# Optimization experiments

Hardware: AMD Instinct MI355X
Metric: run time of the kernel (lower is better)

Reference implementation:

```python
import math
import jax, jax.numpy as jnp
from jax import lax
import numpy as np

D_MODEL = 1024
BATCH = 8
SEQ = 8192
DEPTH = 1

GRID_W = 64
CTX_LEN = 256
DA_HEADS = 8
DA_DH = 64
DA_DV = 2 * DA_DH
Q_BLOCK = 128
GLA_HEADS = 4
GLA_DK = D_MODEL // (2 * GLA_HEADS)
GLA_DV = D_MODEL // GLA_HEADS
GLA_GATE_RANK = 16
GLA_GATE_NORM = 16.0
GLA_CHUNK = 64
D_FF = 4 * D_MODEL
ROPE_THETA = 10000.0
ROPE_AXIS_DIM = DA_DH // 2
N_BRANCH = 2
N_MOD = 6
EPS = 1e-6
IN_WIDTHS = (DA_HEADS * 2 * DA_DH,
             DA_HEADS * 2 * DA_DH,
             DA_HEADS * DA_DV,
             GLA_HEADS * GLA_DK,
             GLA_HEADS * GLA_DK,
             GLA_HEADS * GLA_DV,
             2 * GLA_GATE_RANK,
             GLA_HEADS * GLA_DV,
             N_BRANCH * D_MODEL)
D_IN = sum(IN_WIDTHS)


def rms_norm(x, gain):
    xf = x.astype(jnp.float32)
    y = xf * lax.rsqrt(jnp.mean(xf * xf, axis=-1, keepdims=True) + EPS)
    return (y * gain.astype(jnp.float32)).astype(x.dtype)


def modulate(x, shift, scale):
    return x * (1.0 + scale) + shift


def axial_angles(T):
    rows = T // GRID_W
    r, col = jnp.meshgrid(jnp.arange(rows), jnp.arange(GRID_W), indexing='ij')
    inv = ROPE_THETA ** (-jnp.arange(0, ROPE_AXIS_DIM, 2, dtype=jnp.float32) / ROPE_AXIS_DIM)
    ang_r = r.reshape(-1, 1).astype(jnp.float32) * inv
    ang_c = col.reshape(-1, 1).astype(jnp.float32) * inv
    return ang_r, ang_c


def rotate_half_pairs(x, ang):
    cos = jnp.cos(ang)[:, None, None, :].astype(x.dtype)
    sin = jnp.sin(ang)[:, None, None, :].astype(x.dtype)
    x1, x2 = jnp.split(x, 2, axis=-1)
    return jnp.concatenate([x1 * cos - x2 * sin, x2 * cos + x1 * sin], axis=-1)


def axial_rope(x, ang_r, ang_c):
    return jnp.concatenate([rotate_half_pairs(x[..., :ROPE_AXIS_DIM], ang_r),
                            rotate_half_pairs(x[..., ROPE_AXIS_DIM:], ang_c)], axis=-1)


def diff_attend(q, k, v, lam):
    B, Tq = q.shape[:2]
    nblk = Tq // Q_BLOCK
    qb = q.reshape(B, nblk, Q_BLOCK, DA_HEADS, 2, DA_DH).swapaxes(0, 1)
    scale = DA_DH ** -0.5

    def block(qi):
        s = jnp.einsum('bqhcd,bkhcd->bhcqk', qi, k).astype(jnp.float32) * scale
        p = jax.nn.softmax(s, axis=-1)
        p = p[:, :, 0] - lam * p[:, :, 1]
        return jnp.einsum('bhqk,bkhe->bqhe', p.astype(v.dtype), v)

    o = lax.map(block, qb)
    return o.swapaxes(0, 1).reshape(B, Tq, DA_HEADS, DA_DV)


def gla_chunk_scan(q, k, v, g, state):
    B, H, T, _ = q.shape
    dv = v.shape[-1]
    n = T // GLA_CHUNK

    def chunks(a):
        return jnp.moveaxis(a.astype(jnp.float32).reshape(B, H, n, GLA_CHUNK, a.shape[-1]), 2, 0)

    tri = jnp.tril(jnp.ones((GLA_CHUNK, GLA_CHUNK), dtype=bool))[:, :, None]

    def step(S, inp):
        qc, kc, vc, gc = inp
        b = jnp.cumsum(gc, axis=2)
        o_inter = jnp.einsum('bhik,bhkv->bhiv', qc * jnp.exp(b), S)
        diff = b[:, :, :, None, :] - b[:, :, None, :, :]
        decay = jnp.where(tri, jnp.exp(jnp.where(tri, diff, 0.0)), 0.0)
        A = jnp.einsum('bhik,bhjk,bhijk->bhij', qc, kc, decay)
        o_intra = jnp.einsum('bhij,bhjv->bhiv', A, vc)
        b_last = b[:, :, -1:]
        S = jnp.exp(b_last)[:, :, 0, :, None] * S + jnp.einsum(
            'bhjk,bhjv->bhkv', kc * jnp.exp(b_last - b), vc)
        return S, o_inter + o_intra

    S, o = lax.scan(step, state.astype(jnp.float32), (chunks(q), chunks(k), chunks(v), chunks(g)))
    return jnp.moveaxis(o, 0, 2).reshape(B, H, T, dv), S


def gla_final_state(k, v, g):
    b = jnp.cumsum(g.astype(jnp.float32), axis=2)
    w = jnp.exp(b[:, :, -1:] - b)
    return jnp.einsum('bhtk,bhtv->bhkv', k.astype(jnp.float32) * w, v.astype(jnp.float32))


def flip_t(a):
    return jnp.flip(a, axis=2)


def gla_bidir(q, k, v, g_f, g_b, S_f, S_b):
    o_f, _ = gla_chunk_scan(q, k, v, g_f, S_f)
    o_b, _ = gla_chunk_scan(flip_t(q), flip_t(k), flip_t(v), flip_t(g_b), S_b)
    return o_f + flip_t(o_b)


def project(h, w_in, w_gate_up, b_gate_up):
    B, T = h.shape[:2]
    parts = jnp.split(h @ w_in, np.cumsum(IN_WIDTHS)[:-1].tolist(), axis=-1)
    da_q, da_k, da_v, gq, gk, gv, g_low, g_out, merge = parts
    da_q = da_q.reshape(B, T, DA_HEADS, 2, DA_DH)
    da_k = da_k.reshape(B, T, DA_HEADS, 2, DA_DH)
    da_v = da_v.reshape(B, T, DA_HEADS, DA_DV)

    def heads(a, d):
        return a.reshape(B, T, GLA_HEADS, d).transpose(0, 2, 1, 3)

    gq = heads(gq, GLA_DK) * (GLA_DK ** -0.5)
    gk = heads(gk, GLA_DK)
    gv = heads(gv, GLA_DV)
    gate = jnp.einsum('btzr,zrk->btzk', g_low.reshape(B, T, 2, GLA_GATE_RANK), w_gate_up) + b_gate_up
    gate = jax.nn.log_sigmoid(gate.astype(jnp.float32)) / GLA_GATE_NORM
    g_f = heads(gate[:, :, 0], GLA_DK)
    g_b = heads(gate[:, :, 1], GLA_DK)
    return da_q, da_k, da_v, gq, gk, gv, g_f, g_b, g_out, merge


def finish_and_merge(o_da, o_gla, g_out, merge, p, lam_init):
    B, T = o_da.shape[:2]
    y_da = (rms_norm(o_da, p['da_head_norm']) * (1.0 - lam_init)).reshape(B, T, DA_HEADS * DA_DV)
    o_gla = jnp.swapaxes(o_gla, 1, 2).astype(g_out.dtype)
    y_gla = (rms_norm(o_gla, p['gla_head_norm'])
             * jax.nn.silu(g_out.reshape(B, T, GLA_HEADS, GLA_DV))).reshape(B, T, GLA_HEADS * GLA_DV)
    gates = jax.nn.sigmoid(merge).reshape(B, T, N_BRANCH, D_MODEL)
    y = gates[:, :, 0] * (y_da @ p['w_branch_da']) + gates[:, :, 1] * (y_gla @ p['w_branch_gla'])
    return y @ p['w_out']


def sq_relu_mlp(h, w_ff1, w_ff2):
    return jnp.square(jax.nn.relu(h @ w_ff1)) @ w_ff2


def trunk_layer(x, ctx, mod_lat, mod_ctx, p, layer_idx, update_ctx):
    T = x.shape[1]
    lam_init = 0.8 - 0.6 * math.exp(-0.3 * layer_idx)
    f32 = jnp.float32
    lam = (jnp.exp(jnp.sum(p['lambda_q1'].astype(f32) * p['lambda_k1'].astype(f32)))
           - jnp.exp(jnp.sum(p['lambda_q2'].astype(f32) * p['lambda_k2'].astype(f32))) + lam_init)
    sh1, sc1, gt1, sh2, sc2, gt2 = jnp.split(mod_lat, N_MOD, axis=-1)
    csh1, csc1, cgt1, csh2, csc2, cgt2 = jnp.split(mod_ctx, N_MOD, axis=-1)

    h = modulate(rms_norm(x, p['pre_norm1']), sh1, sc1)
    hc = modulate(rms_norm(ctx, p['pre_norm1']), csh1, csc1)
    da_q, da_k, da_v, gq, gk, gv, g_f, g_b, g_out, merge = project(h, p['w_in'], p['w_gate_up'], p['b_gate_up'])
    cda_q, cda_k, cda_v, cgq, cgk, cgv, cg_f, cg_b, cg_out, cmerge = project(hc, p['w_in'], p['w_gate_up'], p['b_gate_up'])

    ang_r, ang_c = axial_angles(T)
    q_lat = axial_rope(da_q, ang_r, ang_c)
    k_lat = axial_rope(da_k, ang_r, ang_c)
    k_all = jnp.concatenate([k_lat, cda_k], axis=1)
    v_all = jnp.concatenate([da_v, cda_v], axis=1)
    o_da = diff_attend(q_lat, k_all, v_all, lam)

    S_f = gla_final_state(cgk, cgv, cg_f)
    S_b = gla_final_state(flip_t(cgk), flip_t(cgv), flip_t(cg_b))
    o_gla = gla_bidir(gq, gk, gv, g_f, g_b, S_f, S_b)

    y = finish_and_merge(o_da, o_gla, g_out, merge, p, lam_init)
    x_new = x + gt1 * rms_norm(y, p['post_norm1'])

    h2 = modulate(rms_norm(x_new, p['pre_norm2']), sh2, sc2)
    x_new = x_new + gt2 * rms_norm(sq_relu_mlp(h2, p['w_ff1'], p['w_ff2']), p['post_norm2'])

    if update_ctx:
        o_da_c = diff_attend(cda_q, cda_k, cda_v, lam)
        zero_state = jnp.zeros_like(S_f)
        o_gla_c = gla_bidir(cgq, cgk, cgv, cg_f, cg_b, zero_state, zero_state)
        yc = finish_and_merge(o_da_c, o_gla_c, cg_out, cmerge, p, lam_init)
        ctx = ctx + cgt1 * rms_norm(yc, p['post_norm1'])
        hc2 = modulate(rms_norm(ctx, p['pre_norm2']), csh2, csc2)
        ctx = ctx + cgt2 * rms_norm(sq_relu_mlp(hc2, p['w_ff1'], p['w_ff2']), p['post_norm2'])
    return x_new, ctx


def setup_inputs(seed: int = 0) -> dict:
    key = jax.random.key(seed)
    ks = jax.random.split(key, 26)
    D = D_MODEL
    nrm = jax.random.normal
    f32 = jnp.float32

    def gain(k, d):
        return 1.0 + 0.05 * nrm(k, (DEPTH, d), f32)

    return {
        'x': nrm(ks[0], (BATCH, SEQ, D), f32),
        'c': nrm(ks[1], (BATCH, D), f32),
        'ctx': nrm(ks[2], (BATCH, CTX_LEN, D), f32),
        'c_ctx': nrm(ks[3], (D,), f32),
        'w_mod': nrm(ks[4], (DEPTH, D, N_MOD * D), f32) * (0.5 * D ** -0.5),
        'b_mod': 0.01 * nrm(ks[5], (DEPTH, N_MOD * D), f32),
        'pre_norm1': gain(ks[6], D),
        'w_in': nrm(ks[7], (DEPTH, D, D_IN), f32) * D ** -0.5,
        'w_gate_up': nrm(ks[8], (DEPTH, 2, GLA_GATE_RANK, GLA_HEADS * GLA_DK), f32) * GLA_GATE_RANK ** -0.5,
        'b_gate_up': 0.1 * nrm(ks[9], (DEPTH, 2, GLA_HEADS * GLA_DK), f32),
        'lambda_q1': 0.1 * nrm(ks[10], (DEPTH, DA_DH), f32),
        'lambda_k1': 0.1 * nrm(ks[11], (DEPTH, DA_DH), f32),
        'lambda_q2': 0.1 * nrm(ks[12], (DEPTH, DA_DH), f32),
        'lambda_k2': 0.1 * nrm(ks[13], (DEPTH, DA_DH), f32),
        'da_head_norm': gain(ks[14], DA_DV),
        'gla_head_norm': gain(ks[15], GLA_DV),
        'w_branch_da': nrm(ks[16], (DEPTH, DA_HEADS * DA_DV, D), f32) * (DA_HEADS * DA_DV) ** -0.5,
        'w_branch_gla': nrm(ks[17], (DEPTH, GLA_HEADS * GLA_DV, D), f32) * (GLA_HEADS * GLA_DV) ** -0.5,
        'w_out': nrm(ks[18], (DEPTH, D, D), f32) * D ** -0.5,
        'post_norm1': gain(ks[19], D),
        'pre_norm2': gain(ks[20], D),
        'w_ff1': nrm(ks[21], (DEPTH, D, D_FF), f32) * D ** -0.5,
        'w_ff2': nrm(ks[22], (DEPTH, D_FF, D), f32) * D_FF ** -0.5,
        'post_norm2': gain(ks[23], D),
    }


def reference(x, c, ctx, c_ctx, w_mod, b_mod, pre_norm1, w_in, w_gate_up, b_gate_up,
              lambda_q1, lambda_k1, lambda_q2, lambda_k2, da_head_norm, gla_head_norm,
              w_branch_da, w_branch_gla, w_out, post_norm1, pre_norm2, w_ff1, w_ff2, post_norm2):
    for layer in range(DEPTH):
        mod_lat = (jax.nn.silu(c) @ w_mod[layer] + b_mod[layer])[:, None, :]
        mod_ctx = (jax.nn.silu(c_ctx) @ w_mod[layer] + b_mod[layer])[None, None, :]
        p = {
            'pre_norm1': pre_norm1[layer], 'w_in': w_in[layer],
            'w_gate_up': w_gate_up[layer], 'b_gate_up': b_gate_up[layer],
            'lambda_q1': lambda_q1[layer], 'lambda_k1': lambda_k1[layer],
            'lambda_q2': lambda_q2[layer], 'lambda_k2': lambda_k2[layer],
            'da_head_norm': da_head_norm[layer], 'gla_head_norm': gla_head_norm[layer],
            'w_branch_da': w_branch_da[layer], 'w_branch_gla': w_branch_gla[layer],
            'w_out': w_out[layer], 'post_norm1': post_norm1[layer],
            'pre_norm2': pre_norm2[layer], 'w_ff1': w_ff1[layer], 'w_ff2': w_ff2[layer],
            'post_norm2': post_norm2[layer],
        }
        x, ctx = trunk_layer(x, ctx, mod_lat, mod_ctx, p, layer, layer + 1 < DEPTH)
    return x
```

## Files before the change

kernel.hip:

```cpp
#include <hip/hip_runtime.h>
#include <hip/hip_cooperative_groups.h>
#include <cstdio>
namespace cg = cooperative_groups;

typedef unsigned short bf16_t;
typedef short bf16x8 __attribute__((ext_vector_type(8)));
typedef float f32x16 __attribute__((ext_vector_type(16)));
typedef float f32x4 __attribute__((ext_vector_type(4)));
typedef float f32x2 __attribute__((ext_vector_type(2)));
typedef __bf16 bf2_t __attribute__((ext_vector_type(2)));
typedef _Float16 h4_t __attribute__((ext_vector_type(4)));

#define DI __device__ __forceinline__
#define MFMA32(a, b, c) __builtin_amdgcn_mfma_f32_32x32x16_bf16((a), (b), (c), 0, 0, 0)

constexpr int NT = 512;
constexpr int TLAT = 8192, NB = 8, NLAT = 65536, NROW = 67584, TKV = 8448;
constexpr float EPS = 1e-6f;
constexpr size_t MiB = 1048576;
constexpr size_t OFF_WIN = 0;
constexpr size_t OFF_WDA = OFF_WIN + 8448ull * 1024 * 2;
constexpr size_t OFF_WGLA = OFF_WDA + 2 * MiB;
constexpr size_t OFF_WOUT = OFF_WGLA + 2 * MiB;
constexpr size_t OFF_WFF1 = OFF_WOUT + 2 * MiB;
// ... 344 lines not shown
            bf16_t* dst = (isq ? gq : gk) + (size_t)row * 512 + c;
#pragma unroll
            for (int ni = 0; ni < 4; ++ni) {
                uint2 u; u.x = pk2(v[ni][0] * scl, v[ni][1] * scl); u.y = pk2(v[ni][2] * scl, v[ni][3] * scl);
                *(uint2*)(dst + 16 * ni + 4 * q) = u;
            }
        } else if (cb < 5120) {
        } else if (cb < 6144) {
            if (!lat) return;
            bf16_t* dst = sg + (size_t)row * 1024 + (cb - 5120);
#pragma unroll
            for (int ni = 0; ni < 4; ++ni) {
                float s[4];
#pragma unroll
                for (int j = 0; j < 4; ++j) { const float xx = v[ni][j]; s[j] = xx * sigmoidf_(xx); }
                uint2 u; u.x = pk2(s[0], s[1]); u.y = pk2(s[2], s[3]);
                *(uint2*)(dst + 16 * ni + 4 * q) = u;
            }
        } else if (cb < 8192) {
            if (!lat) return;
            bf16_t* dst = mg + (size_t)row * 2048 + (cb - 6144);
#pragma unroll
            for (int ni = 0; ni < 4; ++ni) {
                uint2 u; u.x = pk2(sigmoidf_(v[ni][0]), sigmoidf_(v[ni][1])); u.y = pk2(sigmoidf_(v[ni][2]), sigmoidf_(v[ni][3]));
                *(uint2*)(dst + 16 * ni + 4 * q) = u;
            }
        } else {
            float* dst = glow + (size_t)row * 32;
#pragma unroll
            for (int ni = 0; ni < 2; ++ni) *(f32x4*)(dst + 16 * ni + 4 * q) = v[ni];
        }
    }
};

struct EpiGate0 {
    bf16_t* mg;
    DI void operator()(int row, int cb, const f32x4 (&v)[4], int q) const {
#pragma unroll
        for (int ni = 0; ni < 4; ++ni) {
            const int col = cb + 16 * ni + 4 * q;
            const uint2 m = *(const uint2*)(mg + (size_t)row * 2048 + col);
            uint2 u; u.x = pk2(v[ni][0] * bflo(m.x), v[ni][1] * bfhi(m.x)); u.y = pk2(v[ni][2] * bflo(m.y), v[ni][3] * bfhi(m.y));
            *(uint2*)(mg + (size_t)row * 2048 + col) = u;
        }
    }
};
struct EpiGate1 {
    bf16_t* Y; const bf16_t* mg;
    DI void operator()(int row, int cb, const f32x4 (&v)[4], int q) const {
#pragma unroll
        for (int ni = 0; ni < 4; ++ni) {
            const int col = cb + 16 * ni + 4 * q;
            const uint2 m = *(const uint2*)(mg + (size_t)row * 2048 + 1024 + col);
            const uint2 pr = *(const uint2*)(mg + (size_t)row * 2048 + col);
            uint2 u; u.x = pk2(bflo(pr.x) + v[ni][0] * bflo(m.x), bfhi(pr.x) + v[ni][1] * bfhi(m.x));
            u.y = pk2(bflo(pr.y) + v[ni][2] * bflo(m.y), bfhi(pr.y) + v[ni][3] * bfhi(m.y));
            *(uint2*)(Y + (size_t)row * 1024 + col) = u;
        }
    }
};
template <int ACT>
struct EpiStore {
    bf16_t* O; int ldo;
    DI void operator()(int row, int cb, const f32x4 (&v)[4], int q) const {
#pragma unroll
        for (int ni = 0; ni < 4; ++ni) {
            float s[4];
#pragma unroll
            for (int j = 0; j < 4; ++j) { float xx = v[ni][j]; if (ACT == 1) { xx = fmaxf(xx, 0.f); xx = xx * xx; } s[j] = xx; }
            uint2 u; u.x = pk2(s[0], s[1]); u.y = pk2(s[2], s[3]);
            *(uint2*)(O + (size_t)row * ldo + cb + 16 * ni + 4 * q) = u;
        }
    }
};

DI float quad_max(float v) { v = fmaxf(v, __shfl_xor(v, 16)); v = fmaxf(v, __shfl_xor(v, 32)); return v; }
DI bf16x8 pack8(const f32x4& a, const f32x4& b) {
    typedef unsigned u32x4 __attribute__((ext_vector_type(4)));
    const u32x4 u = {pk2(a[0], a[1]), pk2(a[2], a[3]), pk2(b[0], b[1]), pk2(b[2], b[3])};
    return __builtin_bit_cast(bf16x8, u);
}

template <bool FAST>
DI void attn_kloop(char* smem, char* sdst, const bf16_t* gk0, const bf16_t* gk1, const bf16_t* gv, int comp, int krow0, int ksw, int l15, int qd,
                   const bf16x8 (&qf)[2][2], f32x4 (&O)[2][8], float (&m)[2], float (&l)[2]) {
#define ATT_STAGE(buf, kt_) do { _Pragma("unroll") for (int jj = 0; jj < 2; ++jj) { \
            GLDS16(gk0 + (size_t)((kt_) * 128 + 64 * jj) * 64, sdst + (buf) * 65536 + jj * 8192); \
            GLDS16(gk1 + (size_t)((kt_) * 128 + 64 * jj) * 64, sdst + (buf) * 65536 + 16384 + jj * 8192); } \
            _Pragma("unroll") for (int jj = 0; jj < 4; ++jj) GLDS16(gv + (size_t)(32 * jj) * TKV + (kt_) * 128, sdst + (buf) * 65536 + 32768 + jj * 8192); } while (0)
#define KFRAG(sub_, t_, kd_) (*(const bf16x8*)(skc + (32 * (sub_) + krow0 + 4 * (t_)) * 128 + (((4 * (kd_) + qd) ^ ksw) << 4)))
#define VFRAG(sub_, dt_) (*(const bf16x8*)(sb + 32768 + (16 * (dt_) + l15) * 256 + (((4 * (sub_) + qd) ^ l15) << 4)))
    ATT_STAGE(0, 0);
    asm volatile("s_waitcnt vmcnt(0)" ::: "memory");
    __syncthreads();
    f32x4 sinit[2];
#pragma unroll
    for (int qt = 0; qt < 2; ++qt) { const float v0 = FAST ? -m[qt] : 0.f; sinit[qt] = (f32x4){v0, v0, v0, v0}; }
    constexpr int NKT = TKV / 128;
    for (int kt = 0; kt < NKT; ++kt) {
        const int cur = kt & 1;
        if (kt + 1 < NKT) ATT_STAGE(cur ^ 1, kt + 1);
        const char* sb = smem + cur * 65536;
        const char* skc = sb + comp * 16384;
        if (FAST) {
            bf16x8 kf[2][2];
#pragma unroll
            for (int t = 0; t < 2; ++t)
#pragma unroll
                for (int kd = 0; kd < 2; ++kd) kf[t][kd] = KFRAG(0, t, kd);
            f32x4 Sn[2][2];
#pragma unroll
            for (int qt = 0; qt < 2; ++qt)
#pragma unroll
                for (int t = 0; t < 2; ++t) { Sn[qt][t] = MFMA16(kf[t][0], qf[qt][0], sinit[qt]); Sn[qt][t] = MFMA16(kf[t][1], qf[qt][1], Sn[qt][t]); }
#pragma unroll
            for (int sub = 0; sub < 4; ++sub) {
                f32x4 Sc[2][2];
#pragma unroll
                for (int qt = 0; qt < 2; ++qt)
#pragma unroll
                    for (int t = 0; t < 2; ++t) Sc[qt][t] = Sn[qt][t];
                bf16x8 va[4], vb[4];
#pragma unroll
                for (int dt = 0; dt < 4; ++dt) va[dt] = VFRAG(sub, dt);
                if (sub < 3) {
#pragma unroll
                    for (int t = 0; t < 2; ++t)
#pragma unroll
                        for (int kd = 0; kd < 2; ++kd) kf[t][kd] = KFRAG(sub + 1, t, kd);
                }
                __builtin_amdgcn_sched_barrier(0);
                bf16x8 pb[2];
#pragma unroll
                for (int qt = 0; qt < 2; ++qt) {
                    f32x4 p0, p1;
#pragma unroll
                    for (int i = 0; i < 4; ++i) { p0[i] = __builtin_amdgcn_exp2f(Sc[qt][0][i]); p1[i] = __builtin_amdgcn_exp2f(Sc[qt][1][i]); l[qt] += p0[i] + p1[i]; }
                    pb[qt] = pack8(p0, p1);
                }
#pragma unroll
                for (int dt = 0; dt < 4; ++dt) vb[dt] = VFRAG(sub, 4 + dt);
                __builtin_amdgcn_sched_barrier(0);
#pragma unroll
                for (int dt = 0; dt < 4; ++dt) {
                    O[0][dt] = MFMA16(va[dt], pb[0], O[0][dt]);
                    O[1][dt] = MFMA16(va[dt], pb[1], O[1][dt]);
                    if (sub < 3) Sn[dt >> 1][dt & 1] = MFMA16(kf[dt & 1][0], qf[dt >> 1][0], sinit[dt >> 1]);
                }
#pragma unroll
                for (int dt = 0; dt < 4; ++dt) {
                    O[0][4 + dt] = MFMA16(vb[dt], pb[0], O[0][4 + dt]);
                    O[1][4 + dt] = MFMA16(vb[dt], pb[1], O[1][4 + dt]);
                    if (sub < 3) Sn[dt >> 1][dt & 1] = MFMA16(kf[dt & 1][1], qf[dt >> 1][1], Sn[dt >> 1][dt & 1]);
                }
            }
        } else {
#pragma unroll 1
            for (int sub = 0; sub < 4; ++sub) {
                f32x4 S[2][2];
#pragma unroll
                for (int qt = 0; qt < 2; ++qt)
#pragma unroll
                    for (int t = 0; t < 2; ++t) { S[qt][t] = MFMA16(KFRAG(sub, t, 0), qf[qt][0], sinit[qt]); S[qt][t] = MFMA16(KFRAG(sub, t, 1), qf[qt][1], S[qt][t]); }
                bf16x8 pb[2];
#pragma unroll
                for (int qt = 0; qt < 2; ++qt) {
                    float mt = fmaxf(fmaxf(fmaxf(S[qt][0][0], S[qt][0][1]), fmaxf(S[qt][0][2], S[qt][0][3])), fmaxf(fmaxf(S[qt][1][0], S[qt][1][1]), fmaxf(S[qt][1][2], S[qt][1][3])));
                    mt = quad_max(mt);
                    if (mt > m[qt]) {
                        const float al = __builtin_amdgcn_exp2f(m[qt] - mt);
                        l[qt] *= al;
#pragma unroll
                        for (int dt = 0; dt < 8; ++dt) O[qt][dt] *= al;
                        m[qt] = mt;
                    }
                    f32x4 p0, p1;
#pragma unroll
                    for (int i = 0; i < 4; ++i) { p0[i] = __builtin_amdgcn_exp2f(S[qt][0][i] - m[qt]); p1[i] = __builtin_amdgcn_exp2f(S[qt][1][i] - m[qt]); l[qt] += p0[i] + p1[i]; }
                    pb[qt] = pack8(p0, p1);
                }
#pragma unroll
                for (int dt = 0; dt < 8; ++dt) {
                    const bf16x8 vf = VFRAG(sub, dt);
                    O[0][dt] = MFMA16(vf, pb[0], O[0][dt]);
                    O[1][dt] = MFMA16(vf, pb[1], O[1][dt]);
                }
            }
        }
        asm volatile("s_waitcnt vmcnt(0)" ::: "memory");
        __syncthreads();
    }
#undef ATT_STAGE
#undef KFRAG
#undef VFRAG
}

DI void phase_attn(const Params& p, char* smem) {
    const int tid = get_tid(), lane = tid & 63, w = tid >> 6, l15 = lane & 15, qd = lane >> 4;
    const int g = w >> 1, comp = w & 1;
    const bf16_t* Q = (const bf16_t*)(p.ws + R_Q);
    const bf16_t* Kk = (const bf16_t*)(p.ws + R_K);
    const bf16_t* Vt = (const bf16_t*)(p.ws + R_VT);
    const float* kmax = (const float*)(p.ws + OFF_KMAX);
    bf16_t* YDA = (bf16_t*)(p.ws + R_H);
    float d1 = 0.f, d2 = 0.f;
    for (int i = 0; i < 64; ++i) { d1 += p.lq1[i] * p.lk1[i]; d2 += p.lq2[i] * p.lk2[i]; }
    const float lam = __expf(d1) - __expf(d2) + 0.2f;
    const int krs = 8 * w + (lane >> 3), kcs = (lane & 7) ^ (((lane >> 4) & 1) | ((w & 3) << 1));
    const int vrs = 4 * w + (lane >> 4), vcs = (lane & 15) ^ ((4 * w + (lane >> 4)) & 15);
    const int krow0 = 8 * (l15 >> 2) + (l15 & 3);
    const int ksw = ((l15 >> 1) & 1) | (((l15 >> 2) & 3) << 1);
    float* xbuf = (float*)smem + g * 4096;
    char* sdst = smem + w * 1024;
    for (int id = blockIdx.x; id < 4096; id += gridDim.x) {
        const int x = id & 7, j = id >> 3, bh = (j >> 6) * 8 + x, qti = j & 63;
        const int b = bh >> 3, h = bh & 7;
        bf16x8 qf[2][2];
        float mb[2];
        const float kb = sqrtf(kmax[(bh * 2 + comp) * 2] + kmax[(bh * 2 + comp) * 2 + 1]);
#pragma unroll
        for (int qt = 0; qt < 2; ++qt) {
            const bf16_t* qp = Q + ((size_t)(bh * 2 + comp) * TLAT + qti * 128 + g * 32 + 16 * qt + l15) * 64 + qd * 8;
            qf[qt][0] = *(const bf16x8*)qp; qf[qt][1] = *(const bf16x8*)(qp + 32);
            float qn = 0.f;
#pragma unroll
            for (int kd = 0; kd < 2; ++kd)
#pragma unroll
                for (int e = 0; e < 8; ++e) { const float qv = __uint_as_float(((unsigned)(unsigned short)qf[qt][kd][e]) << 16); qn += qv * qv; }
            qn = quad_sum(qn);
            mb[qt] = sqrtf(qn) * kb * 1.01f + 1e-3f;
        }
        const bf16_t* gk0 = Kk + ((size_t)(bh * 2 + 0) * TKV + krs) * 64 + kcs * 8;
        const bf16_t* gk1 = gk0 + (size_t)TKV * 64;
        const bf16_t* gv = Vt + ((size_t)bh * 128 + vrs) * TKV + vcs * 8;
        f32x4 O[2][8];
#pragma unroll
        for (int qt = 0; qt < 2; ++qt)
#pragma unroll
            for (int d = 0; d < 8; ++d) O[qt][d] = (f32x4){0.f, 0.f, 0.f, 0.f};
        float m[2], l[2] = {0.f, 0.f};
        const int slow = __syncthreads_or(!(mb[0] <= 60.0f && mb[1] <= 60.0f));
        if (!slow) { m[0] = mb[0]; m[1] = mb[1]; attn_kloop<true>(smem, sdst, gk0, gk1, gv, comp, krow0, ksw, l15, qd, qf, O, m, l); }
        else { m[0] = -INFINITY; m[1] = -INFINITY; attn_kloop<false>(smem, sdst, gk0, gk1, gv, comp, krow0, ksw, l15, qd, qf, O, m, l); }
        l[0] = quad_sum(l[0]); l[1] = quad_sum(l[1]);
        if (comp == 1) {
#pragma unroll
            for (int qt = 0; qt < 2; ++qt) {
                const float i1 = lam / l[qt];
#pragma unroll
                for (int d = 0; d < 8; ++d)
#pragma unroll
                    for (int i = 0; i < 4; ++i) xbuf[((qt * 8 + d) * 4 + i) * 64 + lane] = O[qt][d][i] * i1;
            }
        }
        __syncthreads();
        if (comp == 0) {
#pragma unroll
            for (int qt = 0; qt < 2; ++qt) {
                const float i0 = 1.0f / l[qt];
                float ss = 0.f;
#pragma unroll
                for (int d = 0; d < 8; ++d)
#pragma unroll
                    for (int i = 0; i < 4; ++i) { const float o = O[qt][d][i] * i0 - xbuf[((qt * 8 + d) * 4 + i) * 64 + lane]; O[qt][d][i] = o; ss += o * o; }
                ss = quad_sum(ss);
                const float rs = rsqrtf(ss * (1.0f / 128.0f) + EPS) * 0.8f;
                const int t = qti * 128 + g * 32 + 16 * qt + l15;
                bf16_t* dst = YDA + ((size_t)b * TLAT + t) * 1024 + h * 128;
#pragma unroll
                for (int d = 0; d < 8; ++d) {
                    const int dv = 16 * d + 4 * qd;
                    const f32x4 hn = *(const f32x4*)(p.da_hn + dv);
                    uint2 u; u.x = pk2(O[qt][d][0] * rs * hn.x, O[qt][d][1] * rs * hn.y); u.y = pk2(O[qt][d][2] * rs * hn.z, O[qt][d][3] * rs * hn.w);
                    *(uint2*)(dst + dv) = u;
                }
            }
        }
    }
}

DI void phase_gate(const Params& p, char* smem) {
    const int tid = get_tid();
    const float* glow = (const float*)(p.ws + OFF_GLOW);
    float* sg = (float*)smem;
    float wf[16], wb[16];
#pragma unroll
    for (int r = 0; r < 16; ++r) { wf[r] = p.w_gate_up[(size_t)r * 512 + tid]; wb[r] = p.w_gate_up[(size_t)(16 + r) * 512 + tid]; }
    const float biasf = p.b_gate_up[tid], biasb = p.b_gate_up[512 + tid];
    _Float16* BF = (_Float16*)(p.ws + R_BF);
    _Float16* BB = (_Float16*)(p.ws + R_BB);
    for (int ch = blockIdx.x; ch < 1056; ch += gridDim.x) {
        __syncthreads();
        *(f32x4*)(sg + tid * 4) = *(const f32x4*)(glow + (size_t)ch * 2048 + tid * 4);
        __syncthreads();
        float run = 0.f;
#pragma unroll 4
        for (int i = 0; i < 64; ++i) {
            const float* gl = sg + i * 32;
            float a = biasf;
#pragma unroll
            for (int r = 0; r < 16; ++r) a = fmaf(gl[r], wf[r], a);
            const float ls = fminf(a, 0.f) - __logf(1.0f + __expf(-fabsf(a)));
            run += ls * (1.4426950408889634f / 16.0f);
            BF[(size_t)(ch * 64 + i) * 512 + tid] = (_Float16)run;
        }
        run = 0.f;
#pragma unroll 4
        for (int i = 63; i >= 0; --i) {
            const float* gl = sg + i * 32 + 16;
            float a = biasb;
#pragma unroll
            for (int r = 0; r < 16; ++r) a = fmaf(gl[r], wb[r], a);
            const float ls = fminf(a, 0.f) - __logf(1.0f + __expf(-fabsf(a)));
            run += ls * (1.4426950408889634f / 16.0f);
            BB[(size_t)(ch * 64 + i) * 512 + tid] = (_Float16)run;
        }
    }
}

struct GlaRegs { uint2 k[2][2], q[2][2], bb[2][2], bl[2][2]; uint4 v[2]; };

DI void phase_gla(const Params& p, char* smem) {
    const int tid = get_tid(), lane = tid & 63, w = tid >> 6, l31 = lane & 31, hh = lane >> 5;
    const int unit = blockIdx.x, dir = unit & 1, dvh = (unit >> 1) & 1, bh = unit >> 2, b = bh >> 2, h = bh & 3;
    const bf16_t* gq = (const bf16_t*)(p.ws + R_GQ);
    const bf16_t* gk = (const bf16_t*)(p.ws + R_GK);
    const bf16_t* gvT = (const bf16_t*)(p.ws + R_GVT) + (size_t)(bh * 256 + dvh * 128) * TKV;
    const _Float16* B16 = (const _Float16*)(p.ws + (dir ? R_BB : R_BF));
    bf16_t* Oo = (bf16_t*)(p.ws + (dir ? R_OB : R_OF));
    char* sQt = smem;
    char* sKt = smem + 16384;
    char* sKh = smem + 32768;
    char* sVT = smem + 49152;
    char* sA = smem + 81920;
    float* sD = (float*)(smem + 90112);
    f32x16 S[4];
#pragma unroll
    for (int k = 0; k < 4; ++k)
#pragma unroll
        for (int e = 0; e < 16; ++e) S[k][e] = 0.f;
    const int sw = (l31 >> 1) & 7;
    GlaRegs R;
    auto chunk_info = [&](int step, int& rowbase, int& tcol, bool& emit) {
        if (step < 4) { const int cc = dir ? 3 - step : step; rowbase = NLAT + b * 256 + cc * 64; tcol = TLAT + cc * 64; emit = false; }
        else { const int cc = dir ? 127 - (step - 4) : step - 4; rowbase = b * TLAT + cc * 64; tcol = cc * 64; emit = true; }
    };
    auto load_chunk = [&](int step) {
        int rowbase, tcol; bool emit; chunk_info(step, rowbase, tcol, emit);
        const int rl = rowbase + (dir ? 0 : 63);
#pragma unroll
        for (int i = 0; i < 2; ++i) {
            const int item = tid + NT * i, tok = item >> 4, c = item & 15, d0 = 16 * (c >> 1) + 4 * (c & 1);
            const size_t ro = (size_t)(rowbase + tok) * 512 + h * 128 + d0;
            R.k[i][0] = *(const uint2*)(gk + ro); R.k[i][1] = *(const uint2*)(gk + ro + 8);
            if (emit) { R.q[i][0] = *(const uint2*)(gq + ro); R.q[i][1] = *(const uint2*)(gq + ro + 8); }
            else { R.q[i][0] = make_uint2(0, 0); R.q[i][1] = make_uint2(0, 0); }
            R.bb[i][0] = *(const uint2*)(B16 + ro); R.bb[i][1] = *(const uint2*)(B16 + ro + 8);
            const size_t rlo = (size_t)rl * 512 + h * 128 + d0;
            R.bl[i][0] = *(const uint2*)(B16 + rlo); R.bl[i][1] = *(const uint2*)(B16 + rlo + 8);
        }
#pragma unroll
        for (int i = 0; i < 2; ++i) R.v[i] = *(const uint4*)(gvT + (size_t)((tid >> 3) + 64 * i) * TKV + tcol + (tid & 7) * 8);
    };
    auto stage_chunk = [&]() {
#pragma unroll
        for (int i = 0; i < 2; ++i) {
            const int item = tid + NT * i, tok = item >> 4, c = item & 15, d0 = 16 * (c >> 1) + 4 * (c & 1);
            float qo[8], ko[8];
#pragma unroll
            for (int g = 0; g < 2; ++g) {
                const h4_t bv = __builtin_bit_cast(h4_t, R.bb[i][g]), lv = __builtin_bit_cast(h4_t, R.bl[i][g]);
                const float kk[4] = {bflo(R.k[i][g].x), bfhi(R.k[i][g].x), bflo(R.k[i][g].y), bfhi(R.k[i][g].y)};
                const float qq[4] = {bflo(R.q[i][g].x), bfhi(R.q[i][g].x), bflo(R.q[i][g].y), bfhi(R.q[i][g].y)};
#pragma unroll
                for (int j = 0; j < 4; ++j) {
                    const float bb = (float)bv[j], bl = (float)lv[j];
                    qo[4 * g + j] = qq[j] * __builtin_amdgcn_exp2f(bb);
                    ko[4 * g + j] = kk[j] * __builtin_amdgcn_exp2f(-bb);
                    const float kh = kk[j] * __builtin_amdgcn_exp2f(bl - bb);
                    const int dk = d0 + 8 * g + j;
                    *(bf16_t*)(sKh + dk * 128 + ((((tok >> 3) ^ ((dk >> 1) & 7))) << 4) + (tok & 7) * 2) = bf1(kh);
                }
            }
            const int po = tok * 256 + ((c ^ (tok & 15)) << 4);
            uint4 uq, uk;
            uq.x = pk2(qo[0], qo[1]); uq.y = pk2(qo[2], qo[3]); uq.z = pk2(qo[4], qo[5]); uq.w = pk2(qo[6], qo[7]);
            uk.x = pk2(ko[0], ko[1]); uk.y = pk2(ko[2], ko[3]); uk.z = pk2(ko[4], ko[5]); uk.w = pk2(ko[6], ko[7]);
            *(uint4*)(sQt + po) = uq; *(uint4*)(sKt + po) = uk;
        }
#pragma unroll
        for (int i = 0; i < 2; ++i) {
            const int row = (tid >> 3) + 64 * i, scn = tid & 7;
            *(uint4*)(sVT + row * 128 + ((scn ^ ((row >> 1) & 7)) << 4)) = R.v[i];
        }
        if (tid < 16) {
            const int d0 = 16 * (tid >> 1) + 4 * (tid & 1);
#pragma unroll
            for (int g = 0; g < 2; ++g) {
                const h4_t lv = __builtin_bit_cast(h4_t, R.bl[0][g]);
#pragma unroll
                for (int j = 0; j < 4; ++j) sD[d0 + 8 * g + j] = __builtin_amdgcn_exp2f((float)lv[j]);
            }
        }
    };
    load_chunk(0);
    for (int step = 0; step < 132; ++step) {
        int rowbase, tcol; bool emit; chunk_info(step, rowbase, tcol, emit);
// ... 121 lines not shown
DI void phase_rows(const Params& p, char* smem, int panel) {
    float* md = (float*)smem;
    const int tid = get_tid(), lane = tid & 63, w = tid >> 6;
    const bf16_t* Yin = (const bf16_t*)(p.ws + (MODE == 0 ? R_Y2 : R_Y3));
    bf16_t* H2 = (bf16_t*)(p.ws + R_H2);
    const float* pn = MODE == 0 ? p.post_norm1 : p.post_norm2;
    for (int tile = panel; tile == panel; ++tile) {
        const int r = tile >> 5;
        __syncthreads();
        if (MODE == 0) { load_mod(p, r, 2, md); load_mod(p, r, 3, md + 1024); load_mod(p, r, 4, md + 2048); }
        else load_mod(p, r, 5, md);
        __syncthreads();
        for (int i = 0; i < 32; ++i) {
            const int row = tile * 256 + w * 32 + i;
            float y[16]; float ss = 0.f;
#pragma unroll
            for (int j = 0; j < 4; ++j) {
                const uint2 u = *(const uint2*)(Yin + (size_t)row * 1024 + lane * 4 + 256 * j);
                y[4 * j] = bflo(u.x); y[4 * j + 1] = bfhi(u.x); y[4 * j + 2] = bflo(u.y); y[4 * j + 3] = bfhi(u.y);
                ss += y[4 * j] * y[4 * j] + y[4 * j + 1] * y[4 * j + 1] + y[4 * j + 2] * y[4 * j + 2] + y[4 * j + 3] * y[4 * j + 3];
            }
            ss = wave_sum(ss);
            const float rs = rsqrtf(ss * (1.0f / 1024.0f) + EPS);
            float xn[16]; float s2 = 0.f;
#pragma unroll
            for (int j = 0; j < 4; ++j) {
                const int col = lane * 4 + 256 * j;
                const float* xs = (MODE == 0 ? p.x : (const float*)p.out) + (size_t)row * 1024 + col;
                const f32x4 xv = *(const f32x4*)xs, g = *(const f32x4*)(pn + col), gt = *(const f32x4*)(md + col);
#pragma unroll
                for (int e = 0; e < 4; ++e) { xn[4 * j + e] = xv[e] + gt[e] * (y[4 * j + e] * rs * g[e]); s2 += xn[4 * j + e] * xn[4 * j + e]; }
                f32x4 ov = {xn[4 * j], xn[4 * j + 1], xn[4 * j + 2], xn[4 * j + 3]};
                *(f32x4*)(p.out + (size_t)row * 1024 + col) = ov;
            }
            if (MODE == 0) {
                s2 = wave_sum(s2);
                const float rs2 = rsqrtf(s2 * (1.0f / 1024.0f) + EPS);
#pragma unroll
                for (int j = 0; j < 4; ++j) {
                    const int col = lane * 4 + 256 * j;
                    const f32x4 g = *(const f32x4*)(p.pre_norm2 + col), sh = *(const f32x4*)(md + 1024 + col), sc = *(const f32x4*)(md + 2048 + col);
                    float o[4];
#pragma unroll
                    for (int e = 0; e < 4; ++e) o[e] = xn[4 * j + e] * rs2 * g[e] * (1.f + sc[e]) + sh[e];
                    uint2 u; u.x = pk2(o[0], o[1]); u.y = pk2(o[2], o[3]);
                    *(uint2*)(H2 + (size_t)row * 1024 + col) = u;
                }
            }
        }
    }
}

DI void gsync(unsigned* bar, unsigned k) {
    __syncthreads();
    const unsigned epoch = k * gridDim.x;
    if (threadIdx.x == 0) {
        __threadfence();
        atomicAdd(bar, 1u);
        while (__hip_atomic_load(bar, __ATOMIC_RELAXED, __HIP_MEMORY_SCOPE_AGENT) < epoch) __builtin_amdgcn_s_sleep(1);
        __threadfence();
    }
    __syncthreads();
}

__global__ void __launch_bounds__(NT) fwd_megakernel(Params p) {
    __shared__ __attribute__((aligned(16))) char smem[131072];
    cg::grid_group grid = cg::this_grid();
    char* ws = p.ws;
    unsigned* bar = (unsigned*)(ws + OFF_BAR);
    phase_prep(p, smem);
    grid.sync();
    phase_h(p, smem);
    gsync(bar, 1u);
    {
        EpiIn e; e.Q = (bf16_t*)(ws + R_Q); e.Kk = (bf16_t*)(ws + R_K); e.Vt = (bf16_t*)(ws + R_VT); e.gq = (bf16_t*)(ws + R_GQ); e.gk = (bf16_t*)(ws + R_GK);
        e.gvT = (bf16_t*)(ws + R_GVT); e.sg = (bf16_t*)(ws + R_SG); e.mg = (bf16_t*)p.out; e.glow = (float*)(ws + OFF_GLOW); e.rope = (const float*)(ws + OFF_ROPE); e.kmax = (float*)(ws + OFF_KMAX);
        gemm_phase_ex<true>((const bf16_t*)(ws + R_H), 1024, (const bf16_t*)(ws + OFF_WIN), 1024, 1024, 264, 33, smem, e, blockIdx.x, gridDim.x);
    }
    gsync(bar, 2u);
    phase_attn(p, smem);
    gsync(bar, 3u);
    phase_gate(p, smem);
    gsync(bar, 4u);
    if (blockIdx.x < 128) phase_gla(p, smem);
    else {
        EpiGate0 e0; e0.mg = (bf16_t*)p.out;
        gemm_phase_ex<false>((const bf16_t*)(ws + R_H), 1024, (const bf16_t*)(ws + OFF_WDA), 1024, 1024, 256, 4, smem, e0, blockIdx.x - 128, gridDim.x - 128);
        const long gsz2 = (long)(gridDim.x - 128) * NT, gtid2 = (long)(blockIdx.x - 128) * NT + get_tid();
        repack<0>(p.w_bgla, 1024, 1024, (bf16_t*)(ws + OFF_WGLA), 1024, gtid2, gsz2);
        repack<0>(p.w_out, 1024, 1024, (bf16_t*)(ws + OFF_WOUT), 1024, gtid2, gsz2);
        repack<0>(p.w_ff1, 1024, 4096, (bf16_t*)(ws + OFF_WFF1), 4096, gtid2, gsz2);
        repack<0>(p.w_ff2, 4096, 1024, (bf16_t*)(ws + OFF_WFF2), 1024, gtid2, gsz2);
    }
    gsync(bar, 5u);
    for (int panel = blockIdx.x; panel < 256; panel += gridDim.x) phase_combine(p, panel);
    gsync(bar, 6u);
    for (int panel = blockIdx.x; panel < 256; panel += gridDim.x) {
        { EpiGate1 e1; e1.Y = (bf16_t*)(ws + R_Y); e1.mg = (const bf16_t*)p.out;
          gemm_panel((const bf16_t*)(ws + R_YGLA), 1024, (const bf16_t*)(ws + OFF_WGLA), 1024, 1024, panel, 4, smem, e1); }
        __syncthreads();
        { EpiStore<0> e; e.O = (bf16_t*)(ws + R_Y2); e.ldo = 1024;
          gemm_panel((const bf16_t*)(ws + R_Y), 1024, (const bf16_t*)(ws + OFF_WOUT), 1024, 1024, panel, 4, smem, e); }
        __syncthreads();
        phase_rows<0>(p, smem, panel);
        __syncthreads();
        { EpiStore<1> e; e.O = (bf16_t*)(ws + R_U); e.ldo = 4096;
          gemm_panel((const bf16_t*)(ws + R_H2), 1024, (const bf16_t*)(ws + OFF_WFF1), 1024, 1024, panel, 16, smem, e); }
        __syncthreads();
        { EpiStore<0> e; e.O = (bf16_t*)(ws + R_Y3); e.ldo = 1024;
          gemm_panel((const bf16_t*)(ws + R_U), 4096, (const bf16_t*)(ws + OFF_WFF2), 4096, 4096, panel, 4, smem, e); }
        __syncthreads();
        phase_rows<1>(p, smem, panel);
        __syncthreads();
    }
}

extern "C" void kernel_launch(void* const* d_in, const int* in_sizes, int n_in, void* d_out, int out_size, void* d_ws, size_t ws_size, hipStream_t stream) {
    static int grid_blocks = 0;
    if (!grid_blocks) {
        int dev = 0, cus = 0, per_cu = 0;
        hipGetDevice(&dev);
        hipDeviceGetAttribute(&cus, hipDeviceAttributeMultiprocessorCount, dev);
        hipOccupancyMaxActiveBlocksPerMultiprocessor(&per_cu, fwd_megakernel, NT, 0);
        if (per_cu < 1) per_cu = 1;
        grid_blocks = cus * per_cu;
        if (grid_blocks > 256) grid_blocks = 256;
    }
    Params p{};
    const float* const* in = (const float* const*)d_in;
    p.x = in[0]; p.c = in[1]; p.ctx = in[2]; p.c_ctx = in[3]; p.w_mod = in[4]; p.b_mod = in[5]; p.pre_norm1 = in[6]; p.w_in = in[7];
    p.w_gate_up = in[8]; p.b_gate_up = in[9]; p.lq1 = in[10]; p.lk1 = in[11]; p.lq2 = in[12]; p.lk2 = in[13]; p.da_hn = in[14]; p.gla_hn = in[15];
    p.w_bda = in[16]; p.w_bgla = in[17]; p.w_out = in[18]; p.post_norm1 = in[19]; p.pre_norm2 = in[20]; p.w_ff1 = in[21]; p.w_ff2 = in[22]; p.post_norm2 = in[23];
    p.out = (float*)d_out; p.ws = (char*)d_ws;
    hipMemsetAsync((char*)d_ws + OFF_BAR, 0, 256, stream);
    void* args[] = {&p};
    hipError_t e = hipLaunchCooperativeKernel((void*)fwd_megakernel, dim3(grid_blocks), dim3(NT), args, 0, stream);
    if (e != hipSuccess) fprintf(stderr, "cooperative launch failed: %s (grid %d)\n", hipGetErrorString(e), grid_blocks);
}
```

Before: 8.227 ms.

## Prefetch next attention tile, MFMA row-sums, flexible GLA split, phase-wide tail GEMMs

Attention now prefetches the first K/V tile of the block's next work item during the last k-tile of the current one, so the prologue load stalls disappear. The fast path computes softmax row sums with an MFMA against a ones vector instead of scalar adds plus a cross-lane reduction. The GLA scan and the concurrent GEMM/repack work are split adaptively when the grid has fewer than 192 blocks. The per-panel tail chain becomes grid-wide GEMM phases separated by extra global barriers. The added barriers and the xbuf moving to a different shared-memory offset trade sync cost for better load balance.

New measurement: 8.160 ms. About the same (-0.8%).

```diff
diff --git a/kernel.hip b/kernel.hip
--- a/kernel.hip
+++ b/kernel.hip
@@ -450,24 +450,28 @@
 }
 
 template <bool FAST>
-DI void attn_kloop(char* smem, char* sdst, const bf16_t* gk0, const bf16_t* gk1, const bf16_t* gv, int comp, int krow0, int ksw, int l15, int qd,
-                   const bf16x8 (&qf)[2][2], f32x4 (&O)[2][8], float (&m)[2], float (&l)[2]) {
-#define ATT_STAGE(buf, kt_) do { _Pragma("unroll") for (int jj = 0; jj < 2; ++jj) { \
-            GLDS16(gk0 + (size_t)((kt_) * 128 + 64 * jj) * 64, sdst + (buf) * 65536 + jj * 8192); \
-            GLDS16(gk1 + (size_t)((kt_) * 128 + 64 * jj) * 64, sdst + (buf) * 65536 + 16384 + jj * 8192); } \
-            _Pragma("unroll") for (int jj = 0; jj < 4; ++jj) GLDS16(gv + (size_t)(32 * jj) * TKV + (kt_) * 128, sdst + (buf) * 65536 + 32768 + jj * 8192); } while (0)
+DI void attn_kloop(char* smem, char* sdst, const bf16_t* gk0, const bf16_t* gk1, const bf16_t* gv, bool first, bool has_next, const bf16_t* ngk0, const bf16_t* ngk1, const bf16_t* ngv,
+                   int comp, int krow0, int ksw, int l15, int qd, const bf16x8 (&qf)[2][2], f32x4 (&O)[2][8], float (&m)[2], float (&l)[2]) {
+#define ATT_STAGE_P(pk0, pk1, pv, buf, kt_) do { _Pragma("unroll") for (int jj = 0; jj < 2; ++jj) { \
+            GLDS16(pk0 + (size_t)((kt_) * 128 + 64 * jj) * 64, sdst + (buf) * 65536 + jj * 8192); \
+            GLDS16(pk1 + (size_t)((kt_) * 128 + 64 * jj) * 64, sdst + (buf) * 65536 + 16384 + jj * 8192); } \
+            _Pragma("unroll") for (int jj = 0; jj < 4; ++jj) GLDS16(pv + (size_t)(32 * jj) * TKV + (kt_) * 128, sdst + (buf) * 65536 + 32768 + jj * 8192); } while (0)
+#define ATT_STAGE(buf, kt_) ATT_STAGE_P(gk0, gk1, gv, buf, kt_)
 #define KFRAG(sub_, t_, kd_) (*(const bf16x8*)(skc + (32 * (sub_) + krow0 + 4 * (t_)) * 128 + (((4 * (kd_) + qd) ^ ksw) << 4)))
 #define VFRAG(sub_, dt_) (*(const bf16x8*)(sb + 32768 + (16 * (dt_) + l15) * 256 + (((4 * (sub_) + qd) ^ l15) << 4)))
-    ATT_STAGE(0, 0);
-    asm volatile("s_waitcnt vmcnt(0)" ::: "memory");
-    __syncthreads();
-    f32x4 sinit[2];
-#pragma unroll
-    for (int qt = 0; qt < 2; ++qt) { const float v0 = FAST ? -m[qt] : 0.f; sinit[qt] = (f32x4){v0, v0, v0, v0}; }
+    if (first) {
+        ATT_STAGE(0, 0);
+        asm volatile("s_waitcnt vmcnt(0)" ::: "memory");
+        __syncthreads();
+    }
+    f32x4 sinit[2], Ls[2];
+#pragma unroll
+    for (int qt = 0; qt < 2; ++qt) { const float v0 = FAST ? -m[qt] : 0.f; sinit[qt] = (f32x4){v0, v0, v0, v0}; Ls[qt] = (f32x4){0.f, 0.f, 0.f, 0.f}; }
     constexpr int NKT = TKV / 128;
     for (int kt = 0; kt < NKT; ++kt) {
         const int cur = kt & 1;
         if (kt + 1 < NKT) ATT_STAGE(cur ^ 1, kt + 1);
+        else if (has_next) ATT_STAGE_P(ngk0, ngk1, ngv, cur ^ 1, 0);
         const char* sb = smem + cur * 65536;
         const char* skc = sb + comp * 16384;
         if (FAST) {
@@ -481,6 +485,7 @@
             for (int qt = 0; qt < 2; ++qt)
 #pragma unroll
                 for (int t = 0; t < 2; ++t) { Sn[qt][t] = MFMA16(kf[t][0], qf[qt][0], sinit[qt]); Sn[qt][t] = MFMA16(kf[t][1], qf[qt][1], Sn[qt][t]); }
+            const bf16x8 ones = {0x3F80, 0x3F80, 0x3F80, 0x3F80, 0x3F80, 0x3F80, 0x3F80, 0x3F80};
 #pragma unroll
             for (int sub = 0; sub < 4; ++sub) {
                 f32x4 Sc[2][2];
@@ -503,7 +508,7 @@
                 for (int qt = 0; qt < 2; ++qt) {
                     f32x4 p0, p1;
 #pragma unroll
-                    for (int i = 0; i < 4; ++i) { p0[i] = __builtin_amdgcn_exp2f(Sc[qt][0][i]); p1[i] = __builtin_amdgcn_exp2f(Sc[qt][1][i]); l[qt] += p0[i] + p1[i]; }
+                    for (int i = 0; i < 4; ++i) { p0[i] = __builtin_amdgcn_exp2f(Sc[qt][0][i]); p1[i] = __builtin_amdgcn_exp2f(Sc[qt][1][i]); }
                     pb[qt] = pack8(p0, p1);
                 }
 #pragma unroll
@@ -521,6 +526,8 @@
                     O[1][4 + dt] = MFMA16(vb[dt], pb[1], O[1][4 + dt]);
                     if (sub < 3) Sn[dt >> 1][dt & 1] = MFMA16(kf[dt & 1][1], qf[dt >> 1][1], Sn[dt >> 1][dt & 1]);
                 }
+                Ls[0] = MFMA16(ones, pb[0], Ls[0]);
+                Ls[1] = MFMA16(ones, pb[1], Ls[1]);
             }
         } else {
 #pragma unroll 1
@@ -559,8 +566,11 @@
         __syncthreads();
     }
 #undef ATT_STAGE
+#undef ATT_STAGE_P
 #undef KFRAG
 #undef VFRAG
+    if (FAST) { l[0] = Ls[0][0]; l[1] = Ls[1][0]; }
+    else { l[0] = quad_sum(l[0]); l[1] = quad_sum(l[1]); }
 }
 
 DI void phase_attn(const Params& p, char* smem) {
@@ -578,7 +588,7 @@
     const int vrs = 4 * w + (lane >> 4), vcs = (lane & 15) ^ ((4 * w + (lane >> 4)) & 15);
     const int krow0 = 8 * (l15 >> 2) + (l15 & 3);
     const int ksw = ((l15 >> 1) & 1) | (((l15 >> 2) & 3) << 1);
-    float* xbuf = (float*)smem + g * 4096;
+    float* xbuf = (float*)(smem + 65536) + g * 4096;
     char* sdst = smem + w * 1024;
     for (int id = blockIdx.x; id < 4096; id += gridDim.x) {
         const int x = id & 7, j = id >> 3, bh = (j >> 6) * 8 + x, qti = j & 63;
@@ -601,6 +611,11 @@
         const bf16_t* gk0 = Kk + ((size_t)(bh * 2 + 0) * TKV + krs) * 64 + kcs * 8;
         const bf16_t* gk1 = gk0 + (size_t)TKV * 64;
         const bf16_t* gv = Vt + ((size_t)bh * 128 + vrs) * TKV + vcs * 8;
+        const bool first = id == (int)blockIdx.x, has_next = id + (int)gridDim.x < 4096;
+        const int nid = has_next ? id + gridDim.x : id, nbh = ((nid >> 3) >> 6) * 8 + (nid & 7);
+        const bf16_t* ngk0 = Kk + ((size_t)(nbh * 2 + 0) * TKV + krs) * 64 + kcs * 8;
+        const bf16_t* ngk1 = ngk0 + (size_t)TKV * 64;
+        const bf16_t* ngv = Vt + ((size_t)nbh * 128 + vrs) * TKV + vcs * 8;
         f32x4 O[2][8];
 #pragma unroll
         for (int qt = 0; qt < 2; ++qt)
@@ -608,9 +623,8 @@
             for (int d = 0; d < 8; ++d) O[qt][d] = (f32x4){0.f, 0.f, 0.f, 0.f};
         float m[2], l[2] = {0.f, 0.f};
         const int slow = __syncthreads_or(!(mb[0] <= 60.0f && mb[1] <= 60.0f));
-        if (!slow) { m[0] = mb[0]; m[1] = mb[1]; attn_kloop<true>(smem, sdst, gk0, gk1, gv, comp, krow0, ksw, l15, qd, qf, O, m, l); }
-        else { m[0] = -INFINITY; m[1] = -INFINITY; attn_kloop<false>(smem, sdst, gk0, gk1, gv, comp, krow0, ksw, l15, qd, qf, O, m, l); }
-        l[0] = quad_sum(l[0]); l[1] = quad_sum(l[1]);
+        if (!slow) { m[0] = mb[0]; m[1] = mb[1]; attn_kloop<true>(smem, sdst, gk0, gk1, gv, first, has_next, ngk0, ngk1, ngv, comp, krow0, ksw, l15, qd, qf, O, m, l); }
+        else { m[0] = -INFINITY; m[1] = -INFINITY; attn_kloop<false>(smem, sdst, gk0, gk1, gv, first, has_next, ngk0, ngk1, ngv, comp, krow0, ksw, l15, qd, qf, O, m, l); }
         if (comp == 1) {
 #pragma unroll
             for (int qt = 0; qt < 2; ++qt) {
@@ -688,9 +702,9 @@
 
 struct GlaRegs { uint2 k[2][2], q[2][2], bb[2][2], bl[2][2]; uint4 v[2]; };
 
-DI void phase_gla(const Params& p, char* smem) {
+DI void phase_gla(const Params& p, char* smem, int unit) {
     const int tid = get_tid(), lane = tid & 63, w = tid >> 6, l31 = lane & 31, hh = lane >> 5;
-    const int unit = blockIdx.x, dir = unit & 1, dvh = (unit >> 1) & 1, bh = unit >> 2, b = bh >> 2, h = bh & 3;
+    const int dir = unit & 1, dvh = (unit >> 1) & 1, bh = unit >> 2, b = bh >> 2, h = bh & 3;
     const bf16_t* gq = (const bf16_t*)(p.ws + R_GQ);
     const bf16_t* gk = (const bf16_t*)(p.ws + R_GK);
     const bf16_t* gvT = (const bf16_t*)(p.ws + R_GVT) + (size_t)(bh * 256 + dvh * 128) * TKV;
@@ -978,11 +992,13 @@
     gsync(bar, 3u);
     phase_gate(p, smem);
     gsync(bar, 4u);
-    if (blockIdx.x < 128) phase_gla(p, smem);
-    else {
+    const bool split = gridDim.x >= 192;
+    const int nscan = split ? 128 : (int)gridDim.x, oth0 = split ? 128 : 0, noth = (int)gridDim.x - oth0;
+    if ((int)blockIdx.x < nscan) { for (int unit = blockIdx.x; unit < 128; unit += nscan) { __syncthreads(); phase_gla(p, smem, unit); } }
+    if ((int)blockIdx.x >= oth0) {
         EpiGate0 e0; e0.mg = (bf16_t*)p.out;
-        gemm_phase_ex<false>((const bf16_t*)(ws + R_H), 1024, (const bf16_t*)(ws + OFF_WDA), 1024, 1024, 256, 4, smem, e0, blockIdx.x - 128, gridDim.x - 128);
-        const long gsz2 = (long)(gridDim.x - 128) * NT, gtid2 = (long)(blockIdx.x - 128) * NT + get_tid();
+        gemm_phase_ex<false>((const bf16_t*)(ws + R_H), 1024, (const bf16_t*)(ws + OFF_WDA), 1024, 1024, 256, 4, smem, e0, blockIdx.x - oth0, noth);
+        const long gsz2 = (long)noth * NT, gtid2 = (long)(blockIdx.x - oth0) * NT + get_tid();
         repack<0>(p.w_bgla, 1024, 1024, (bf16_t*)(ws + OFF_WGLA), 1024, gtid2, gsz2);
         repack<0>(p.w_out, 1024, 1024, (bf16_t*)(ws + OFF_WOUT), 1024, gtid2, gsz2);
         repack<0>(p.w_ff1, 1024, 4096, (bf16_t*)(ws + OFF_WFF1), 4096, gtid2, gsz2);
@@ -991,24 +1007,21 @@
     gsync(bar, 5u);
     for (int panel = blockIdx.x; panel < 256; panel += gridDim.x) phase_combine(p, panel);
     gsync(bar, 6u);
-    for (int panel = blockIdx.x; panel < 256; panel += gridDim.x) {
-        { EpiGate1 e1; e1.Y = (bf16_t*)(ws + R_Y); e1.mg = (const bf16_t*)p.out;
-          gemm_panel((const bf16_t*)(ws + R_YGLA), 1024, (const bf16_t*)(ws + OFF_WGLA), 1024, 1024, panel, 4, smem, e1); }
-        __syncthreads();
-        { EpiStore<0> e; e.O = (bf16_t*)(ws + R_Y2); e.ldo = 1024;
-          gemm_panel((const bf16_t*)(ws + R_Y), 1024, (const bf16_t*)(ws + OFF_WOUT), 1024, 1024, panel, 4, smem, e); }
-        __syncthreads();
-        phase_rows<0>(p, smem, panel);
-        __syncthreads();
-        { EpiStore<1> e; e.O = (bf16_t*)(ws + R_U); e.ldo = 4096;
-          gemm_panel((const bf16_t*)(ws + R_H2), 1024, (const bf16_t*)(ws + OFF_WFF1), 1024, 1024, panel, 16, smem, e); }
-        __syncthreads();
-        { EpiStore<0> e; e.O = (bf16_t*)(ws + R_Y3); e.ldo = 1024;
-          gemm_panel((const bf16_t*)(ws + R_U), 4096, (const bf16_t*)(ws + OFF_WFF2), 4096, 4096, panel, 4, smem, e); }
-        __syncthreads();
-        phase_rows<1>(p, smem, panel);
-        __syncthreads();
-    }
+    { EpiGate1 e1; e1.Y = (bf16_t*)(ws + R_Y); e1.mg = (const bf16_t*)p.out;
+      gemm_phase((const bf16_t*)(ws + R_YGLA), 1024, (const bf16_t*)(ws + OFF_WGLA), 1024, 1024, 256, 4, smem, e1); }
+    gsync(bar, 7u);
+    { EpiStore<0> e; e.O = (bf16_t*)(ws + R_Y2); e.ldo = 1024;
+      gemm_phase((const bf16_t*)(ws + R_Y), 1024, (const bf16_t*)(ws + OFF_WOUT), 1024, 1024, 256, 4, smem, e); }
+    gsync(bar, 8u);
+    for (int panel = blockIdx.x; panel < 256; panel += gridDim.x) phase_rows<0>(p, smem, panel);
+    gsync(bar, 9u);
+    { EpiStore<1> e; e.O = (bf16_t*)(ws + R_U); e.ldo = 4096;
+      gemm_phase((const bf16_t*)(ws + R_H2), 1024, (const bf16_t*)(ws + OFF_WFF1), 1024, 1024, 256, 16, smem, e); }
+    gsync(bar, 10u);
+    { EpiStore<0> e; e.O = (bf16_t*)(ws + R_Y3); e.ldo = 1024;
+      gemm_phase((const bf16_t*)(ws + R_U), 4096, (const bf16_t*)(ws + OFF_WFF2), 4096, 4096, 256, 4, smem, e); }
+    gsync(bar, 11u);
+    for (int panel = blockIdx.x; panel < 256; panel += gridDim.x) phase_rows<1>(p, smem, panel);
 }
 
 extern "C" void kernel_launch(void* const* d_in, const int* in_sizes, int n_in, void* d_out, int out_size, void* d_ws, size_t ws_size, hipStream_t stream) {
```
